# Kernel tuning notes

Measured on AMD Instinct MI355X. Metric: run time of the kernel, lower is better.

## Reference

```python
import math
import jax
import jax.numpy as jnp
from jax import lax

D_MODEL = 1024
BATCH = 8
SEQ = 8192
DEPTH = 2

GRID_W = 64
CTX_LEN = 256
EPS = 1e-6

HY_WIDTH = 384
HY_ORDER = 2
HY_BANDS = 8
HY_FEAT = 1 + 2 * HY_BANDS
HY_FILTER_HIDDEN = 64
HY_FILTER_OUT = 2 * HY_ORDER * HY_WIDTH
HY_MIN_DECAY = -math.log(1e-2) / 1.5
HY_MAX_DECAY = -math.log(1e-2) / 0.3

S5_WIDTH = 384
S5_GROUP = 16
S5_GROUPS = S5_WIDTH // S5_GROUP
S5_STATE = 64
S5_MIN_STEP = 1e-3
S5_MAX_STEP = 1e-1

MLA_HEADS = 8
MLA_NOPE = 64
MLA_ROPE = 32
MLA_V = 64
MLA_Q_LORA = 512
MLA_KV_LORA = 256
MLA_WIDTH = MLA_HEADS * MLA_V
MLA_SCALE = (MLA_NOPE + MLA_ROPE) ** -0.5
ROPE_THETA = 10000.0
Q_BLOCK = 128

FFN_HIDDEN = 2816

N_BRANCH = 3
COL_S5 = 0
COL_KV = COL_S5 + S5_WIDTH
COL_KR = COL_KV + MLA_KV_LORA
COL_Q = COL_KR + MLA_ROPE
COL_HY = COL_Q + MLA_Q_LORA
COL_GATE = COL_HY + (HY_ORDER + 1) * HY_WIDTH
IN_WIDTH = COL_GATE + N_BRANCH * D_MODEL
CTX_SIDE_COLS = COL_Q


def rmsnorm(x, g):
    xf = x.astype(jnp.float32)
    y = xf * lax.rsqrt(jnp.mean(xf * xf, axis=-1, keepdims=True) + EPS)
    return (y * g.astype(jnp.float32)).astype(x.dtype)


def dwconv3(x, w, b):
    xp = jnp.pad(x, ((0, 0), (1, 1), (0, 0)))
    return xp[:, :-2] * w[0] + xp[:, 1:-1] * w[1] + xp[:, 2:] * w[2] + b


def hyena_filters(L, f_w1, f_b1, f_w2, f_b2, f_w3, f_freq, f_decay):
    t = jnp.arange(L, dtype=jnp.float32)[:, None]
    t_norm = t / L
    bands = jnp.arange(1, HY_BANDS + 1, dtype=jnp.float32)
    ang = (2.0 * math.pi / L) * t * bands
    feats = jnp.concatenate([t_norm, jnp.cos(ang), jnp.sin(ang)], axis=-1)
    freq = f_freq.astype(jnp.float32)
    z = jnp.sin(freq * (feats @ f_w1.astype(jnp.float32) + f_b1.astype(jnp.float32)))
    z = jnp.sin(freq * (z @ f_w2.astype(jnp.float32) + f_b2.astype(jnp.float32)))
    h = (z @ f_w3.astype(jnp.float32)) * jnp.exp(-t_norm * jnp.abs(f_decay.astype(jnp.float32)))
    h = h.reshape(L, 2, HY_ORDER, HY_WIDTH)
    h = h / jnp.sum(jnp.abs(h), axis=(0, 1), keepdims=True)
    return h[:, 0], h[:, 1]


def bidir_long_conv(u, hf, hb, bias):
    L = u.shape[1]
    C = u.shape[2]
    taps = jnp.concatenate([hf, jnp.zeros((1, C), hf.dtype), hb[:0:-1]], axis=0)
    u_f = jnp.fft.rfft(u.astype(jnp.float32), n=2 * L, axis=1)
    t_f = jnp.fft.rfft(taps, n=2 * L, axis=0)
    y = jnp.fft.irfft(u_f * t_f[None], n=2 * L, axis=1)[:, :L]
    return (y + u.astype(jnp.float32) * bias.astype(jnp.float32)).astype(u.dtype)


def hyena(p, conv_w, conv_b, hf, hb, bias):
    z = dwconv3(p, conv_w, conv_b)
    parts = jnp.split(z, HY_ORDER + 1, axis=-1)
    u = parts[0]
    for o in range(HY_ORDER):
        u = parts[o + 1] * bidir_long_conv(u, hf[:, o], hb[:, o], bias[o])
    return u


def s5_discretize(lam_re, lam_im, log_step, b_re, b_im):
    lam = lax.complex(lam_re.astype(jnp.float32), lam_im.astype(jnp.float32))
    step = jnp.exp(log_step.astype(jnp.float32))[:, None]
    a_bar = jnp.exp(lam * step)
    b_bar = ((a_bar - 1.0) / lam)[..., None] * lax.complex(b_re.astype(jnp.float32), b_im.astype(jnp.float32))
    return a_bar, b_bar


def _linear_recurrence_combine(left, right):
    a_l, b_l = left
    a_r, b_r = right
    return a_r * a_l, a_r * b_l + b_r


def s5_states(u, a_bar, b_bar, h0):
    L = u.shape[1]
    bu = jnp.einsum('blgc,gnc->blgn', u.astype(jnp.complex64), b_bar)
    if h0 is not None:
        bu = bu.at[:, 0].add(a_bar * h0)
    a = jnp.broadcast_to(a_bar, (1, L) + a_bar.shape)
    _, h = lax.associative_scan(_linear_recurrence_combine, (a, bu), axis=1)
    return h


def s5_readout(h, c_mat):
    return jnp.real(jnp.einsum('blgn,gcn->blgc', h, c_mat))


def s5_glu(y, w_glu):
    y = jax.nn.gelu(y)
    a, g = jnp.split(y @ w_glu.astype(jnp.float32), 2, axis=-1)
    return a * jax.nn.sigmoid(g)


def _flip(s, flip):
    return s[:, ::-1] if flip else s


def s5_branch(u, uc, lam_re, lam_im, log_step, b_re, b_im, c_re, c_im, d_skip, w_glu, with_ctx_out):
    B, L, _ = u.shape
    Lc = uc.shape[1]
    uf = u.astype(jnp.float32)
    ucf = uc.astype(jnp.float32)
    ug = uf.reshape(B, L, S5_GROUPS, S5_GROUP)
    ucg = ucf.reshape(B, Lc, S5_GROUPS, S5_GROUP)
    d32 = d_skip.astype(jnp.float32)
    y = d32 * uf
    yc = d32 * ucf if with_ctx_out else None
    for d in range(2):
        a_bar, b_bar = s5_discretize(lam_re[d], lam_im[d], log_step[d], b_re[d], b_im[d])
        c_mat = lax.complex(c_re[d].astype(jnp.float32), c_im[d].astype(jnp.float32))
        flip = d == 1
        hc = s5_states(_flip(ucg, flip), a_bar, b_bar, None)
        h = s5_states(_flip(ug, flip), a_bar, b_bar, hc[:, -1])
        y = y + _flip(s5_readout(h, c_mat), flip).reshape(B, L, S5_WIDTH)
        if with_ctx_out:
            yc = yc + _flip(s5_readout(hc, c_mat), flip).reshape(B, Lc, S5_WIDTH)
    out = s5_glu(y, w_glu).astype(u.dtype)
    out_c = s5_glu(yc, w_glu).astype(uc.dtype) if with_ctx_out else None
    return out, out_c


def axial_rope_tables(L):
    rows = L // GRID_W
    row = jnp.repeat(jnp.arange(rows, dtype=jnp.float32), GRID_W)
    col = jnp.tile(jnp.arange(GRID_W, dtype=jnp.float32), rows)
    n_ax = MLA_ROPE // 4
    inv = ROPE_THETA ** (-jnp.arange(n_ax, dtype=jnp.float32) / n_ax)
    ang = jnp.concatenate([row[:, None] * inv, col[:, None] * inv], axis=-1)
    return jnp.cos(ang), jnp.sin(ang)


def apply_rope(x, cos, sin):
    half = x.shape[-1] // 2
    x1 = x[..., :half].astype(jnp.float32)
    x2 = x[..., half:].astype(jnp.float32)
    c = cos[None, :, None, :]
    s = sin[None, :, None, :]
    return jnp.concatenate([x1 * c - x2 * s, x1 * s + x2 * c], axis=-1).astype(x.dtype)


def mla_keys_values(p_kv, p_kr, g_kv, w_ukv, rope):
    B, L, _ = p_kv.shape
    kv = (rmsnorm(p_kv, g_kv) @ w_ukv).reshape(B, L, MLA_HEADS, MLA_NOPE + MLA_V)
    k_nope, v = kv[..., :MLA_NOPE], kv[..., MLA_NOPE:]
    k_rope = p_kr[:, :, None, :]
    if rope is not None:
        k_rope = apply_rope(k_rope, rope[0], rope[1])
    k = jnp.concatenate([k_nope, jnp.broadcast_to(k_rope, (B, L, MLA_HEADS, MLA_ROPE))], axis=-1)
    return k, v


def mla_queries(p_q, g_q, w_uq, rope):
    B, L, _ = p_q.shape
    q = (rmsnorm(p_q, g_q) @ w_uq).reshape(B, L, MLA_HEADS, MLA_NOPE + MLA_ROPE)
    q_nope, q_rope = q[..., :MLA_NOPE], q[..., MLA_NOPE:]
    if rope is not None:
        q_rope = apply_rope(q_rope, rope[0], rope[1])
    return jnp.concatenate([q_nope, q_rope], axis=-1) * MLA_SCALE


def attention(q, k, v):
    s = jnp.einsum('bqhd,bkhd->bhqk', q, k, preferred_element_type=jnp.float32)
    p = jax.nn.softmax(s, axis=-1)
    return jnp.einsum('bhqk,bkhd->bqhd', p.astype(v.dtype), v)


def blocked_attention(q, k, v):
    B, L, H, Dk = q.shape
    nb = L // Q_BLOCK
    qb = q.reshape(B, nb, Q_BLOCK, H, Dk).transpose(1, 0, 2, 3, 4)
    ob = lax.map(lambda q_blk: attention(q_blk, k, v), qb)
    return ob.transpose(1, 0, 2, 3, 4).reshape(B, L, H, ob.shape[-1])


def merge_branches(p_gate, y_hy, y_s5, y_mla, w_br_hy, w_br_s5, w_br_mla, w_o):
    g_hy, g_s5, g_mla = jnp.split(jax.nn.sigmoid(p_gate), N_BRANCH, axis=-1)
    merged = g_hy * (y_hy @ w_br_hy) + g_s5 * (y_s5 @ w_br_s5) + g_mla * (y_mla @ w_br_mla)
    return merged @ w_o


def conv_ffn(h, w_up, conv_w, conv_b, w_down):
    a = dwconv3(h @ w_up, conv_w, conv_b)
    u, g = jnp.split(a, 2, axis=-1)
    return (jax.nn.silu(u) * g) @ w_down


def setup_inputs(seed: int = 0) -> dict:
    key = jax.random.key(seed)
    ks = iter(jax.random.split(key, 64))

    def nrm(shape, scale):
        return jax.random.normal(next(ks), shape, jnp.float32) * scale

    def gain(shape):
        return 1.0 + nrm(shape, 0.01)

    D = D_MODEL
    G, N, CG = S5_GROUPS, S5_STATE, S5_GROUP
    HID = HY_FILTER_HIDDEN
    n_idx = jnp.arange(N, dtype=jnp.float32)
    return {
        "x": nrm((BATCH, SEQ, D), 1.0),
        "c": nrm((BATCH, D), 1.0),
        "ctx": nrm((BATCH, CTX_LEN, D), 1.0),
        "c_ctx": nrm((D,), 1.0),
        "w_mod": nrm((DEPTH, D, 6 * D), 0.5 * D ** -0.5),
        "b_mod": nrm((DEPTH, 6 * D), 0.01),
        "norm1_g": gain((DEPTH, D)),
        "norm2_g": gain((DEPTH, D)),
        "w_in": nrm((DEPTH, D, IN_WIDTH), D ** -0.5),
        "hy_conv_w": nrm((DEPTH, 3, (HY_ORDER + 1) * HY_WIDTH), 3 ** -0.5),
        "hy_conv_b": nrm((DEPTH, (HY_ORDER + 1) * HY_WIDTH), 0.01),
        "hy_f_w1": nrm((DEPTH, HY_FEAT, HID), HY_FEAT ** -0.5),
        "hy_f_b1": nrm((DEPTH, HID), 0.1),
        "hy_f_w2": nrm((DEPTH, HID, HID), HID ** -0.5),
        "hy_f_b2": nrm((DEPTH, HID), 0.1),
        "hy_f_w3": nrm((DEPTH, HID, HY_FILTER_OUT), HID ** -0.5),
        "hy_f_freq": 1.0 + nrm((DEPTH, HID), 0.1),
        "hy_f_decay": jax.random.uniform(next(ks), (DEPTH, HY_FILTER_OUT), jnp.float32, HY_MIN_DECAY, HY_MAX_DECAY),
        "hy_bias": nrm((DEPTH, HY_ORDER, HY_WIDTH), 1.0),
        "s5_lam_re": -0.5 + nrm((DEPTH, 2, G, N), 0.01),
        "s5_lam_im": math.pi * n_idx + nrm((DEPTH, 2, G, N), 0.01),
# ... rest of the reference not shown
```

## Files before the change

### kernel.hip

```cpp
#include <hip/hip_runtime.h>
#include <hip/hip_cooperative_groups.h>
#include <cstdio>
namespace cg = cooperative_groups;

typedef _Float16 h16;
typedef _Float16 h16x8 __attribute__((ext_vector_type(8)));
typedef _Float16 h16x4 __attribute__((ext_vector_type(4)));
typedef float f32x4 __attribute__((ext_vector_type(4)));
typedef float f32x16 __attribute__((ext_vector_type(16)));
#define DI __device__ __forceinline__

constexpr int DM = 1024, NBATCH = 8, SEQ = 8192, CTXL = 256, TLAT = 65536, TCTX = 2048, TT = 67584;
constexpr int KEYS = SEQ + CTXL;
constexpr int NTHREADS = 256;
constexpr float EPS = 1e-6f;
constexpr float QSCALE = 0.10206207261596575f * 1.4426950408889634f;

constexpr int LD1 = 1088, LD2 = 2880;
constexpr long WT_WIN = 0, WT_WGATE = WT_WIN + 2432L * LD1, WT_UKV = WT_WGATE + 3072L * LD1, WT_UQ = WT_UKV + 1024L * 256,
               WT_GLU = WT_UQ + 1024L * 512, WT_BRHY = WT_GLU + 768L * 384, WT_BRS5 = WT_BRHY + 1024L * 384,
               WT_BRMLA = WT_BRS5 + 1024L * 384, WT_WO = WT_BRMLA + 1024L * 512, WT_UP = WT_WO + 1024L * LD1,
               WT_DOWN = WT_UP + 5632L * LD1, WT_LAYER = WT_DOWN + 1024L * LD2;
constexpr size_t al256(size_t x) { return (x + 255) / 256 * 256; }
constexpr size_t OFF_WT = 0;
constexpr size_t OFF_H1 = al256(OFF_WT + 2 * WT_LAYER * 2);
constexpr size_t OFF_U = al256(OFF_H1 + (size_t)TT * LD1 * 2);
constexpr size_t OFF_KVLAT = al256(OFF_U + (size_t)TT * 384 * 2);
constexpr size_t OFF_QLAT = al256(OFF_KVLAT + (size_t)TT * 256 * 2);
constexpr size_t OFF_PHY = al256(OFF_QLAT + (size_t)TT * 512 * 2);
constexpr size_t OFF_PHYC = al256(OFF_PHY + (size_t)NBATCH * 1152 * SEQ * 2);
constexpr size_t OFF_Q = al256(OFF_PHYC + (size_t)NBATCH * 1152 * CTXL * 2);
constexpr size_t OFF_K = al256(OFF_Q + (size_t)64 * KEYS * 96 * 2);
constexpr size_t OFF_VT = al256(OFF_K + (size_t)64 * KEYS * 96 * 2);
constexpr size_t OFF_YS5PRE = al256(OFF_VT + (size_t)64 * 64 * KEYS * 2);
constexpr size_t OFF_YHY = al256(OFF_YS5PRE + (size_t)TT * 384 * 2);
constexpr size_t OFF_FILT = al256(OFF_YHY + (size_t)TT * 384 * 2);
constexpr size_t OFF_TAPSC = al256(OFF_FILT + (size_t)768 * 2 * SEQ * 8);
constexpr size_t OFF_E = al256(OFF_TAPSC + (size_t)768 * 2 * CTXL * 4);
constexpr size_t OFF_XC = al256(OFF_E + (size_t)NBATCH * 2 * 24 * 132 * 64 * 8);
constexpr size_t OFF_MOD = al256(OFF_XC + (size_t)TCTX * 1024 * 4);
constexpr size_t OFF_Z2 = al256(OFF_MOD + (size_t)2 * 9 * 6144 * 4);
constexpr size_t OFF_Z2C = al256(OFF_Z2 + (size_t)2 * SEQ * 64 * 4);
constexpr size_t OFF_S5A = al256(OFF_Z2C + (size_t)2 * CTXL * 64 * 4);
constexpr size_t OFF_S5A64 = al256(OFF_S5A + (size_t)2 * 2 * 24 * 64 * 8);
constexpr size_t OFF_S5B = al256(OFF_S5A64 + (size_t)2 * 2 * 24 * 64 * 8);
constexpr size_t OFF_S5C = al256(OFF_S5B + (size_t)2 * 2 * 24 * 64 * 16 * 8);
constexpr size_t OFF_ROPE = al256(OFF_S5C + (size_t)2 * 2 * 24 * 16 * 128 * 2);
constexpr size_t OFF_END = al256(OFF_ROPE + (size_t)SEQ * 16 * 8);
constexpr size_t OFF_YS5 = OFF_U, OFF_YMLA = OFF_QLAT, OFF_MERGED = OFF_Q, OFF_F = OFF_U, OFF_H2 = OFF_H1;
static_assert(OFF_END <= (size_t)1024 * 1024 * 1024, "workspace over 1 GiB");
static_assert(OFF_F + (size_t)TT * LD2 * 2 <= OFF_FILT, "f alias overruns");
static_assert(OFF_MERGED + (size_t)TT * LD1 * 2 <= OFF_VT, "merged alias overruns");

constexpr int SMEM_BYTES = 73728 + 2048;

struct Params {
  const float* in[41];
  float* out;
  char* ws;
  unsigned long long pad_;
};
enum { I_X = 0, I_C, I_CTX, I_CCTX, I_WMOD, I_BMOD, I_N1G, I_N2G, I_WIN, I_HCW, I_HCB, I_FW1, I_FB1, I_FW2, I_FB2, I_FW3, I_FFREQ,
       I_FDECAY, I_HBIAS, I_LAMRE, I_LAMIM, I_LOGSTEP, I_BRE, I_BIM, I_CRE, I_CIM, I_S5D, I_WGLU, I_GQ, I_WUQ, I_GKV, I_WUKV,
       I_WBRHY, I_WBRS5, I_WBRMLA, I_WO, I_WUP, I_FCW, I_FCB, I_WDOWN, I_FINALG };

DI int tidx() { int t = threadIdx.x; asm volatile("" : "+v"(t)); return t; }
DI int opaque_tid() { return tidx(); }
DI float sigmoidf_(float x) { return 1.f / (1.f + __expf(-x)); }
DI float siluf_(float x) { return x / (1.f + __expf(-x)); }
DI float geluf_(float x) { float z = 0.7978845608028654f * (x + 0.044715f * x * x * x); float t = 1.f - 2.f / (1.f + __expf(2.f * z)); return 0.5f * x * (1.f + t); }
DI float wave_sum(float v) { for (int o = 32; o > 0; o >>= 1) v += __shfl_xor(v, o); return v; }
DI float wave_max(float v) { for (int o = 32; o > 0; o >>= 1) v = fmaxf(v, __shfl_xor(v, o)); return v; }
DI void dsincos(double x, double& s, double& c) {
  const double TWO_PI = 6.283185307179586476925287;
  double r = x - TWO_PI * rint(x / TWO_PI);
  double r2 = r * r, ts = r, tc = 1.0; s = r; c = 1.0;
  for (int k = 1; k <= 15; ++k) { tc = -tc * r2 / (double)((2 * k - 1) * (2 * k)); c += tc; ts = -ts * r2 / (double)((2 * k) * (2 * k + 1)); s += ts; }
}
DI float2 twid(float f) { return make_float2(__builtin_amdgcn_cosf(f), __builtin_amdgcn_sinf(f)); }
DI float2 cmul(float2 a, float2 b) { return make_float2(a.x * b.x - a.y * b.y, a.x * b.y + a.y * b.x); }

struct Tok { int b, pos, ctx, mrow; };
DI Tok tokinfo(int t) { Tok k; if (t < TLAT) { k.b = t >> 13; k.pos = t & 8191; k.ctx = 0; k.mrow = k.b; } else { int u = t - TLAT; k.b = u >> 8; k.pos = u & 255; k.ctx = 1; k.mrow = 8; } return k; }

struct Stg { uint4 a0, a1, a2, a3, b0, b1, b2, b3; };
DI void g_load(Stg& s, const h16* __restrict__ A0, const h16* __restrict__ A1, const h16* __restrict__ A2, const h16* __restrict__ A3,
               const h16* __restrict__ Bp, long b32, int k0) {
  s.a0 = *reinterpret_cast<const uint4*>(A0 + k0); s.a1 = *reinterpret_cast<const uint4*>(A1 + k0);
  s.a2 = *reinterpret_cast<const uint4*>(A2 + k0); s.a3 = *reinterpret_cast<const uint4*>(A3 + k0);
  s.b0 = *reinterpret_cast<const uint4*>(Bp + k0); s.b1 = *reinterpret_cast<const uint4*>(Bp + b32 + k0);
  s.b2 = *reinterpret_cast<const uint4*>(Bp + 2 * b32 + k0); s.b3 = *reinterpret_cast<const uint4*>(Bp + 3 * b32 + k0);
}
DI uint4 zsel(uint4 v, bool ok) { return ok ? v : make_uint4(0, 0, 0, 0); }
DI void s_write(char* sw, const Stg& s, int okm) {
  *reinterpret_cast<uint4*>(sw) = zsel(s.a0, okm & 1); *reinterpret_cast<uint4*>(sw + 32 * 128) = zsel(s.a1, okm & 2);
  *reinterpret_cast<uint4*>(sw + 64 * 128) = zsel(s.a2, okm & 4); *reinterpret_cast<uint4*>(sw + 96 * 128) = zsel(s.a3, okm & 8);
  *reinterpret_cast<uint4*>(sw + 16384) = s.b0; *reinterpret_cast<uint4*>(sw + 16384 + 32 * 128) = s.b1; *reinterpret_cast<uint4*>(sw + 16384 + 64 * 128) = s.b2; *reinterpret_cast<uint4*>(sw + 16384 + 96 * 128) = s.b3;
}
#ifndef PROBE_MFMA
#define PROBE_MFMA 0
#endif
#if PROBE_MFMA
DI void mma_step(f32x4 (&acc)[4][4], const char* sa, const char* sb, int o0, int o1, f32x4 (&dmy)[2][4]) {
#else
DI void mma_step(f32x4 (&acc)[4][4], const char* sa, const char* sb, int o0, int o1) {
#endif
#pragma unroll
  for (int ks = 0; ks < 2; ++ks) {
    h16x8 af[4], bf[4];
    const int o = ks ? o1 : o0;
#pragma unroll
    for (int m = 0; m < 4; ++m) af[m] = *reinterpret_cast<const h16x8*>(sa + m * 16 * 128 + o);
#pragma unroll
    for (int n = 0; n < 4; ++n) bf[n] = *reinterpret_cast<const h16x8*>(sb + n * 16 * 128 + o);
#pragma unroll
    for (int m = 0; m < 4; ++m)
#pragma unroll
      for (int n = 0; n < 4; ++n) acc[m][n] = __builtin_amdgcn_mfma_f32_16x16x32_f16(af[m], bf[n], acc[m][n], 0, 0, 0);
#if PROBE_MFMA
#pragma unroll
    for (int m = 0; m < 2; ++m)
#pragma unroll
      for (int n = 0; n < 4; ++n) dmy[m][n] = __builtin_amdgcn_mfma_f32_16x16x32_f16(af[m + 2], bf[n], dmy[m][n], 0, 0, 0);
#endif
  }
}
DI void gemm_kloop_body(f32x4 (&acc)[4][4], const h16* __restrict__ A, long lda, int a_lo, int a_hi,
                   const h16* __restrict__ Bt, long ldb, int K, char* smem, int tid) {
  const int lane = tid & 63, wid = tid >> 6, wr = wid >> 1, wc = wid & 1, fr = lane & 15, fq = lane >> 4;
#if PROBE_MFMA
  f32x4 dmy[2][4];
  for (int m = 0; m < 2; ++m) for (int n = 0; n < 4; ++n) dmy[m][n] = f32x4{0.f, 0.f, 0.f, 0.f};
#define MMA(a, b, c, d, e) mma_step(a, b, c, d, e, dmy)
#else
#define MMA(a, b, c, d, e) mma_step(a, b, c, d, e)
#endif
  Stg s0, s1;
  const int srow = tid >> 3, skc = tid & 7;
  int okm = 0;
  const h16* Ar[4];
#pragma unroll
  for (int i = 0; i < 4; ++i) { const int row = srow + 32 * i; const bool ok = row >= a_lo && row < a_hi; okm |= ok ? (1 << i) : 0;
    const int rc = min(max(row, a_lo), a_hi - 1); Ar[i] = A + (long)rc * lda + skc * 8; }
  const h16* Bp = Bt + (long)srow * ldb + skc * 8;
  const long b32 = 32 * ldb;
  char* sw = smem + srow * 128 + ((skc ^ ((srow >> 1) & 7)) << 4);
  const char* sra = smem + (wr * 64 + fr) * 128; const char* srb = smem + 16384 + (wc * 64 + fr) * 128;
  const int o0 = (fq ^ ((fr >> 1) & 7)) << 4, o1 = ((4 + fq) ^ ((fr >> 1) & 7)) << 4;
  const int nk = K >> 6;
  g_load(s0, Ar[0], Ar[1], Ar[2], Ar[3], Bp, b32, 0); g_load(s1, Ar[0], Ar[1], Ar[2], Ar[3], Bp, b32, 64);
  s_write(sw, s0, okm); __syncthreads();
  for (int kt = 0; kt + 2 < nk; kt += 2) {
    g_load(s0, Ar[0], Ar[1], Ar[2], Ar[3], Bp, b32, (kt + 2) << 6);
    __builtin_amdgcn_sched_barrier(0);
    MMA(acc, sra, srb, o0, o1);
    __builtin_amdgcn_sched_barrier(0);
    s_write(sw + 32768, s1, okm);
    __syncthreads();
    g_load(s1, Ar[0], Ar[1], Ar[2], Ar[3], Bp, b32, (kt + 3) << 6);
    __builtin_amdgcn_sched_barrier(0);
    MMA(acc, sra + 32768, srb + 32768, o0, o1);
    __builtin_amdgcn_sched_barrier(0);
    s_write(sw, s0, okm);
    __syncthreads();
  }
  MMA(acc, sra, srb, o0, o1);
  s_write(sw + 32768, s1, okm);
  __syncthreads();
  MMA(acc, sra + 32768, srb + 32768, o0, o1);
  __syncthreads();
#if PROBE_MFMA
  { float z = 0.f; asm volatile("" : "+v"(z)); for (int m = 0; m < 2; ++m) for (int n = 0; n < 4; ++n) acc[m][n] += dmy[m][n] * z; }
#endif
#undef MMA
}
#ifndef PROBE_KLOOP
#define PROBE_KLOOP 0
#endif
DI void gemm_kloop(f32x4 (&acc)[4][4], const h16* __restrict__ A, long lda, int a_lo, int a_hi,
                   const h16* __restrict__ Bt, long ldb, int K, char* smem, int tid) {
  gemm_kloop_body(acc, A, lda, a_lo, a_hi, Bt, ldb, K, smem, tid);
}
struct TileWalk { int lb, nlb, m0, Mx, NT, nfull; };
DI TileWalk tw_init(int MT, int NT) { TileWalk w; w.lb = blockIdx.x >> 3; w.nlb = gridDim.x >> 3; w.Mx = MT >> 3; w.m0 = (blockIdx.x & 7) * w.Mx; w.NT = NT; w.nfull = (w.Mx >> 3) * 8 * NT; return w; }
DI int tw_count(const TileWalk& w) { return w.Mx * w.NT; }
DI void tw_decode(const TileWalk& w, int idx, int& mt, int& nt) {
  if (idx < w.nfull) { const int mg = idx / (8 * w.NT), r = idx % (8 * w.NT); nt = r >> 3; mt = w.m0 + mg * 8 + (r & 7); }
  else { const int rem = w.Mx & 7, r = idx - w.nfull; nt = r / rem; mt = w.m0 + (w.Mx & ~7) + r % rem; }
}
DI void stage_acc(const f32x4 (&acc)[4][4], float* Zs, int tid) {
  const int lane = tid & 63, wid = tid >> 6, wr = wid >> 1, wc = wid & 1, fr = lane & 15, fq = lane >> 4;
#pragma unroll
  for (int m = 0; m < 4; ++m)
#pragma unroll
    for (int n = 0; n < 4; ++n)
#pragma unroll
      for (int j = 0; j < 4; ++j) Zs[(wr * 64 + m * 16 + fq * 4 + j) * 132 + wc * 64 + n * 16 + fr] = acc[m][n][j];
  __syncthreads();
}
DI void stage_acc_t(const f32x4 (&acc)[4][4], float* Zs, int tid) {
  const int lane = tid & 63, wid = tid >> 6, wr = wid >> 1, wc = wid & 1, fr = lane & 15, fq = lane >> 4;
#pragma unroll
  for (int m = 0; m < 4; ++m)
#pragma unroll
    for (int n = 0; n < 4; ++n)
      *reinterpret_cast<float4*>(Zs + (wc * 64 + n * 16 + fr) * 132 + wr * 64 + m * 16 + fq * 4) = make_float4(acc[m][n][0], acc[m][n][1], acc[m][n][2], acc[m][n][3]);
  __syncthreads();
}
DI void copy_out_f16(const float* Zs, h16* __restrict__ dst, long row0, long ld, int cb, int tid) {
#pragma unroll
  for (int it = 0; it < 8; ++it) {
    const int chunk = it * 256 + tid, row = chunk >> 4, c8 = (chunk & 15) * 8;
    const float4 x0 = *reinterpret_cast<const float4*>(Zs + row * 132 + c8), x1 = *reinterpret_cast<const float4*>(Zs + row * 132 + c8 + 4);
    h16x8 o; o[0] = (h16)x0.x; o[1] = (h16)x0.y; o[2] = (h16)x0.z; o[3] = (h16)x0.w; o[4] = (h16)x1.x; o[5] = (h16)x1.y; o[6] = (h16)x1.z; o[7] = (h16)x1.w;
    *reinterpret_cast<h16x8*>(dst + (row0 + row) * ld + cb + c8) = o;
  }
}
DI void acc_zero(f32x4 (&acc)[4][4]) {
#pragma unroll
  for (int m = 0; m < 4; ++m)
#pragma unroll
    for (int n = 0; n < 4; ++n) acc[m][n] = f32x4{0.f, 0.f, 0.f, 0.f};
}
DI void row_rms(const h16* __restrict__ A, long lda, int K, float* rs) {
  const int tid = tidx(), row = tid >> 1, half = tid & 1;
  const h16* p = A + (long)row * lda + half * (K >> 1);
  float ss = 0.f;
  for (int k = 0; k < (K >> 1); k += 8) {
    h16x8 v = *reinterpret_cast<const h16x8*>(p + k);
#pragma unroll
    for (int j = 0; j < 8; ++j) { float f = (float)v[j]; ss += f * f; }
  }
  ss += __shfl_xor(ss, 1);
  if (half == 0) rs[row] = rsqrtf(ss / (float)K + EPS);
}
DI int map_interleave(int n, int half) { int tile = n >> 7, r = n & 127, sub = r >> 4, fr = r & 15; int j = tile * 64 + (sub >> 1) * 16 + fr; return (sub & 1) ? half + j : j; }
DI int map_col(int mat, int n) {
  switch (mat) {
    case 0: if (n < 640) return n; if (n < 2304) return n + 32; if (n < 2336) return n - 2304 + 640; return -1;
    case 1: return 2336 + n;
    case 3: { int h = n >> 7, j = n & 127; return j < 96 ? h * 96 + j : -1; }
    case 4: return map_interleave(n, 384);
    case 9: return map_interleave(n, 2816);
    default: return n;
  }
}
struct MatDesc { const float* src; const float* scale; long dst; int K, Nmy, Nsrc, ld; };
DI MatDesc get_mat(const Params& P, int layer, int mat) {
  MatDesc d; d.scale = nullptr;
  d.ld = (mat == 0 || mat == 1 || mat == 8 || mat == 9) ? LD1 : 0;
  switch (mat) {
    case 0: d.src = P.in[I_WIN] + (long)layer * 1024 * 5408; d.dst = WT_WIN; d.K = 1024; d.Nmy = 2432; d.Nsrc = 5408; break;
    case 1: d.src = P.in[I_WIN] + (long)layer * 1024 * 5408; d.dst = WT_WGATE; d.K = 1024; d.Nmy = 3072; d.Nsrc = 5408; break;
    case 2: d.src = P.in[I_WUKV] + (long)layer * 256 * 1024; d.dst = WT_UKV; d.K = 256; d.Nmy = 1024; d.Nsrc = 1024; d.scale = P.in[I_GKV] + layer * 256; break;
    case 3: d.src = P.in[I_WUQ] + (long)layer * 512 * 768; d.dst = WT_UQ; d.K = 512; d.Nmy = 1024; d.Nsrc = 768; d.scale = P.in[I_GQ] + layer * 512; break;
    case 4: d.src = P.in[I_WGLU] + (long)layer * 384 * 768; d.dst = WT_GLU; d.K = 384; d.Nmy = 768; d.Nsrc = 768; break;
    case 5: d.src = P.in[I_WBRHY] + (long)layer * 384 * 1024; d.dst = WT_BRHY; d.K = 384; d.Nmy = 1024; d.Nsrc = 1024; break;
    case 6: d.src = P.in[I_WBRS5] + (long)layer * 384 * 1024; d.dst = WT_BRS5; d.K = 384; d.Nmy = 1024; d.Nsrc = 1024; break;
    case 7: d.src = P.in[I_WBRMLA] + (long)layer * 512 * 1024; d.dst = WT_BRMLA; d.K = 512; d.Nmy = 1024; d.Nsrc = 1024; break;
    case 8: d.src = P.in[I_WO] + (long)layer * 1024 * 1024; d.dst = WT_WO; d.K = 1024; d.Nmy = 1024; d.Nsrc = 1024; break;
    case 9: d.src = P.in[I_WUP] + (long)layer * 1024 * 5632; d.dst = WT_UP; d.K = 1024; d.Nmy = 5632; d.Nsrc = 5632; break;
    default: d.src = P.in[I_WDOWN] + (long)layer * 2816 * 1024; d.dst = WT_DOWN; d.K = 2816; d.Nmy = 1024; d.Nsrc = 1024; d.ld = LD2; break;
  }
  if (d.ld == 0) d.ld = d.K;
  return d;
}
constexpr int WT_TILES_PER_LAYER = 608 + 768 + 64 + 128 + 72 + 96 + 96 + 128 + 256 + 1408 + 704;
DI void item_wt(const Params& P, int item, char* smem) {
  const int layer = item / WT_TILES_PER_LAYER; int r = item % WT_TILES_PER_LAYER;
  const int cnt[11] = {608, 768, 64, 128, 72, 96, 96, 128, 256, 1408, 704};
  int mat = 0;
#pragma unroll
  for (int i = 0; i < 10; ++i) { if (mat == i && r >= cnt[i]) { r -= cnt[i]; mat = i + 1; } }
  MatDesc d = get_mat(P, layer, mat);
  const int kt = d.K >> 6, n0 = (r / kt) * 64, k0 = (r % kt) * 64;
  float* tile = reinterpret_cast<float*>(smem);
  h16* dst = reinterpret_cast<h16*>(P.ws + OFF_WT) + (long)layer * WT_LAYER + d.dst;
  const int tid = tidx(), lx = tid & 63, ly = tid >> 6;
  const int sc = map_col(mat, n0 + lx);
#pragma unroll 4
  for (int i = 0; i < 16; ++i) { int kk = i * 4 + ly; tile[kk * 65 + lx] = sc >= 0 ? d.src[(long)(k0 + kk) * d.Nsrc + sc] : 0.f; }
  __syncthreads();
  const float s = d.scale ? d.scale[k0 + lx] : 1.f;
#pragma unroll 4
  for (int i = 0; i < 16; ++i) { int nn = i * 4 + ly; dst[(long)(n0 + nn) * d.ld + k0 + lx] = (h16)(tile[lx * 65 + nn] * s); }
  __syncthreads();
}
DI void item_mod(const Params& P, int item, char* smem) {
  const int layer = item / 96, n0 = (item % 96) * 64;
  float* s = reinterpret_cast<float*>(smem);
  float* part = s + 9 * 1024;
  const int tid = tidx(), lane = tid & 63, wid = tid >> 6;
  for (int i = tid; i < 9 * 1024; i += NTHREADS) { float v = i < 8192 ? P.in[I_C][i] : P.in[I_CCTX][i - 8192]; s[i] = siluf_(v); }
  __syncthreads();
  const float* w = P.in[I_WMOD] + (long)layer * 1024 * 6144 + n0 + lane;
  float acc[9];
#pragma unroll
  for (int r = 0; r < 9; ++r) acc[r] = 0.f;
  for (int k = wid * 256; k < wid * 256 + 256; ++k) {
    const float wv = w[(long)k * 6144];
#pragma unroll
    for (int r = 0; r < 9; ++r) acc[r] += s[r * 1024 + k] * wv;
  }
#pragma unroll
  for (int r = 0; r < 9; ++r) part[(wid * 9 + r) * 64 + lane] = acc[r];
  __syncthreads();
  float* mod = reinterpret_cast<float*>(P.ws + OFF_MOD) + (long)layer * 9 * 6144;
  for (int i = tid; i < 9 * 64; i += NTHREADS) {
    const int r = i >> 6, c = i & 63;
    mod[r * 6144 + n0 + c] = part[(0 * 9 + r) * 64 + c] + part[(1 * 9 + r) * 64 + c] + part[(2 * 9 + r) * 64 + c] + part[(3 * 9 + r) * 64 + c] + P.in[I_BMOD][layer * 6144 + n0 + c];
  }
  __syncthreads();
}
DI void item_hymlp(const Params& P, int item, char* smem) {
  const int layer = item / 132; int r = item % 132;
  const int isc = r >= 128; const int Lf = isc ? CTXL : SEQ; const int t0 = (isc ? r - 128 : r) * 64;
  float* z1 = reinterpret_cast<float*>(smem);
  const int tid = tidx(), tl = tid >> 2, h0 = (tid & 3) * 16; const int t = t0 + tl;
  const float* w1 = P.in[I_FW1] + layer * 17 * 64; const float* b1 = P.in[I_FB1] + layer * 64;
  const float* w2 = P.in[I_FW2] + layer * 64 * 64; const float* b2 = P.in[I_FB2] + layer * 64; const float* fq = P.in[I_FFREQ] + layer * 64;
  float feat[17]; feat[0] = (float)t / (float)Lf;
#pragma unroll
  for (int k = 1; k <= 8; ++k) { float rev = (float)((t * k) % Lf) / (float)Lf; feat[k] = __builtin_amdgcn_cosf(rev); feat[8 + k] = __builtin_amdgcn_sinf(rev); }
#pragma unroll 4
  for (int j = 0; j < 16; ++j) {
    const int h = h0 + j; float a = b1[h];
#pragma unroll
    for (int f = 0; f < 17; ++f) a += feat[f] * w1[f * 64 + h];
    z1[tl * 65 + h] = __sinf(fq[h] * a);
  }
  __syncthreads();
  float* z2 = isc ? reinterpret_cast<float*>(P.ws + OFF_Z2C) + (long)layer * CTXL * 64 : reinterpret_cast<float*>(P.ws + OFF_Z2) + (long)layer * SEQ * 64;
  float a2[16];
#pragma unroll
  for (int j = 0; j < 16; ++j) a2[j] = b2[h0 + j];
  for (int k = 0; k < 64; ++k) {
    const float zv = z1[tl * 65 + k];
#pragma unroll
    for (int j = 0; j < 16; ++j) a2[j] += zv * w2[k * 64 + h0 + j];
  }
#pragma unroll
  for (int j = 0; j < 16; ++j) z2[(long)t * 64 + h0 + j] = __sinf(fq[h0 + j] * a2[j]);
  __syncthreads();
}
DI void item_s5disc(const Params& P, int item) {
  const int layer = item / 12, dir = (item % 12) / 6, gb = item % 6;
  const int tid = tidx(), g = gb * 4 + (tid >> 6), n = tid & 63;
  const int ld = layer * 2 + dir; const long gi = (long)ld * 24 + g;
  const double lre = P.in[I_LAMRE][gi * 64 + n], lim = P.in[I_LAMIM][gi * 64 + n];
  const double step = exp((double)P.in[I_LOGSTEP][gi]);
  double sn, cs; dsincos(lim * step, sn, cs);
// ... 549 lines not shown
    mx = fmaxf(mx, __shfl_xor(mx, 32));
    const float mnew = fmaxf(m_run, mx);
    const float alpha = __builtin_amdgcn_exp2f(m_run - mnew);
    m_run = mnew;
    float rsum = 0.f;
#pragma unroll
    for (int r = 0; r < 16; ++r) { p0[r] = __builtin_amdgcn_exp2f(p0[r] - mnew); rsum += p0[r]; }
#pragma unroll
    for (int r = 0; r < 16; ++r) { p1[r] = __builtin_amdgcn_exp2f(p1[r] - mnew); rsum += p1[r]; }
    l_run = l_run * alpha + rsum;
    if (__any(alpha != 1.f)) {
#pragma unroll
      for (int r = 0; r < 16; ++r) { o0[r] *= alpha; o1[r] *= alpha; }
    }
#pragma unroll
    for (int kb = 0; kb < 2; ++kb)
#pragma unroll
      for (int s = 0; s < 2; ++s) {
        h16x8 pf;
#pragma unroll
        for (int e = 0; e < 8; ++e) pf[e] = (h16)(kb ? p1[8 * s + e] : p0[8 * s + e]);
        const int koff = (32 * kb + 16 * s + 4 * hi) * 2;
        {
          const h16x4 lo = *reinterpret_cast<const h16x4*>(vs + r32 * 136 + koff), hh = *reinterpret_cast<const h16x4*>(vs + r32 * 136 + koff + 16);
          const h16x8 af = __builtin_shufflevector(lo, hh, 0, 1, 2, 3, 4, 5, 6, 7);
          o0 = __builtin_amdgcn_mfma_f32_32x32x16_f16(af, pf, o0, 0, 0, 0);
        }
        {
          const h16x4 lo = *reinterpret_cast<const h16x4*>(vs + (32 + r32) * 136 + koff), hh = *reinterpret_cast<const h16x4*>(vs + (32 + r32) * 136 + koff + 16);
          const h16x8 af = __builtin_shufflevector(lo, hh, 0, 1, 2, 3, 4, 5, 6, 7);
          o1 = __builtin_amdgcn_mfma_f32_32x32x16_f16(af, pf, o1, 0, 0, 0);
        }
      }
    if (j + 1 < ntiles) swrite((j + 1) & 1);
    __syncthreads();
  }
  const float lt = l_run + __shfl_xor(l_run, 32);
  const float inv = 1.f / lt;
  const int b = bh >> 3, hd = bh & 7; const int q = q0 + wid * 32 + r32;
  const long tok = q < SEQ ? (long)b * SEQ + q : (long)TLAT + b * CTXL + (q - SEQ);
  h16* yr = reinterpret_cast<h16*>(P.ws + OFF_YMLA) + tok * 512 + hd * 64;
#pragma unroll
  for (int g = 0; g < 4; ++g) {
    h16x4 a, c;
#pragma unroll
    for (int e = 0; e < 4; ++e) { a[e] = (h16)(o0[4 * g + e] * inv); c[e] = (h16)(o1[4 * g + e] * inv); }
    *reinterpret_cast<h16x4*>(yr + 8 * g + 4 * hi) = a;
    *reinterpret_cast<h16x4*>(yr + 32 + 8 * g + 4 * hi) = c;
  }
}
DI void item_s5_pass3(const Params& P, int layer, int b, int g, int ck, char* smem) {
  const int lane = tidx() & 63, wid = tidx() >> 6, fr = lane & 15, fq = lane >> 4;
  float* us = reinterpret_cast<float*>(smem + wid * 12800); char* Hs = smem + wid * 12800 + 4096;
  const int tokbase = ck < 4 ? TLAT + b * CTXL + ck * 64 : b * SEQ + (ck - 4) * 64;
  s5_stage_u(reinterpret_cast<const h16*>(P.ws + OFF_U), tokbase, g, us);
  __syncthreads();
  f32x4 yacc[4];
#pragma unroll
  for (int i = 0; i < 4; ++i) yacc[i] = f32x4{0.f, 0.f, 0.f, 0.f};
#pragma unroll
  for (int dir = 0; dir < 2; ++dir) {
    const long gi = (long)(layer * 2 + dir) * 24 + g;
    const float2 a = reinterpret_cast<const float2*>(P.ws + OFF_S5A)[gi * 64 + lane];
    const float2 a64 = reinterpret_cast<const float2*>(P.ws + OFF_S5A64)[gi * 64 + lane];
    const float2* Bb = reinterpret_cast<const float2*>(P.ws + OFF_S5B) + (gi * 64 + lane) * 16;
    float bre[16], bim[16];
#pragma unroll
    for (int c = 0; c < 16; ++c) { const float2 v = Bb[c]; bre[c] = v.x; bim[c] = v.y; }
    const int si = ck < 4 ? (dir ? 3 - ck : ck) : 4 + (dir ? 127 - (ck - 4) : ck - 4);
    const float2* Ep = reinterpret_cast<const float2*>(P.ws + OFF_E) + ((long)((b * 2 + dir) * 24 + g) * 132) * 64 + lane;
    float hr = 0.f, hi = 0.f;
#pragma unroll 16
    for (int i = 0; i < si; ++i) { const float2 e = Ep[(long)i * 64]; const float nr = a64.x * hr - a64.y * hi + e.x, ni = a64.x * hi + a64.y * hr + e.y; hr = nr; hi = ni; }
    const h16* Ct = reinterpret_cast<const h16*>(P.ws + OFF_S5C) + gi * 16 * 128 + fr * 128 + fq * 8;
    h16x8 cf[4];
#pragma unroll
    for (int ks = 0; ks < 4; ++ks) cf[ks] = *reinterpret_cast<const h16x8*>(Ct + ks * 32);
#pragma unroll
    for (int half = 0; half < 2; ++half) {
#pragma unroll 4
      for (int s = 0; s < 32; ++s) {
        const int step = half * 32 + s; const int tau = dir ? 63 - step : step;
        const float4* up = reinterpret_cast<const float4*>(us + tau * 16);
        float br = 0.f, bi = 0.f;
#pragma unroll
        for (int q = 0; q < 4; ++q) { const float4 u = up[q];
          br += bre[q * 4] * u.x + bre[q * 4 + 1] * u.y + bre[q * 4 + 2] * u.z + bre[q * 4 + 3] * u.w;
          bi += bim[q * 4] * u.x + bim[q * 4 + 1] * u.y + bim[q * 4 + 2] * u.z + bim[q * 4 + 3] * u.w; }
        const float nr = a.x * hr - a.y * hi + br, ni = a.x * hi + a.y * hr + bi; hr = nr; hi = ni;
        h16* hrow = reinterpret_cast<h16*>(Hs + (tau & 31) * 272);
        hrow[lane] = (h16)hr; hrow[64 + lane] = (h16)hi;
      }
      __syncthreads();
      const int tb = dir ? 1 - half : half;
#pragma unroll
      for (int sb2 = 0; sb2 < 2; ++sb2)
#pragma unroll
        for (int ks = 0; ks < 4; ++ks) {
          const h16x8 bf = *reinterpret_cast<const h16x8*>(Hs + (sb2 * 16 + fr) * 272 + (ks * 32 + fq * 8) * 2);
          yacc[tb * 2 + sb2] = __builtin_amdgcn_mfma_f32_16x16x32_f16(cf[ks], bf, yacc[tb * 2 + sb2], 0, 0, 0);
        }
      __syncthreads();
    }
  }
  const float* dsk = P.in[I_S5D] + layer * 384 + g * 16 + fq * 4;
  h16* Y = reinterpret_cast<h16*>(P.ws + OFF_YS5PRE);
#pragma unroll
  for (int sbi = 0; sbi < 4; ++sbi) {
    const int tl = sbi * 16 + fr; h16x4 o;
#pragma unroll
    for (int j = 0; j < 4; ++j) o[j] = (h16)geluf_(yacc[sbi][j] + dsk[j] * us[tl * 16 + fq * 4 + j]);
    *reinterpret_cast<h16x4*>(Y + (long)(tokbase + tl) * 384 + g * 16 + fq * 4) = o;
  }
  __syncthreads();
}
DI void phase_mix2(const Params& P, int layer, char* smem) {
  if ((gridDim.x & 7) == 0) {
    const int xcd = blockIdx.x & 7, li = blockIdx.x >> 3, nloc = gridDim.x >> 3;
    for (int k = li; k < 512; k += nloc) item_attn(P, xcd + 8 * (k >> 6), (k & 63) * 128, 0, KEYS / 64, smem);
  } else {
    for (int k = blockIdx.x; k < 4096; k += gridDim.x) item_attn(P, k >> 6, (k & 63) * 128, 0, KEYS / 64, smem);
  }
  const int n_actx = layer == 0 ? 128 : 0;
  const int nck = layer == 0 ? 132 : 128;
  const int n_s5 = NBATCH * 24 * nck / 4;
  for (int it = blockIdx.x; it < n_actx + n_s5; it += gridDim.x) {
    if (it < n_actx) { item_attn(P, it >> 1, SEQ + (it & 1) * 128, SEQ, CTXL / 64, smem); continue; }
    const int w = (it - n_actx) * 4 + (tidx() >> 6);
    const int ck = w % nck + (layer == 0 ? 0 : 4); const int r = w / nck;
    item_s5_pass3(P, layer, r / 24, r % 24, ck, smem);
  }
}
DI void phase_glu(const Params& P, int layer, char* smem) {
  const int tid = tidx(), lane = tid & 63, wid = tid >> 6, wr = wid >> 1, wc = wid & 1, fr = lane & 15, fq = lane >> 4;
  const h16* A = reinterpret_cast<const h16*>(P.ws + OFF_YS5PRE);
  const h16* W = reinterpret_cast<const h16*>(P.ws + OFF_WT) + (long)layer * WT_LAYER + WT_GLU;
  h16* Y = reinterpret_cast<h16*>(P.ws + OFF_YS5);
  const int MT = (layer == 0 ? TT : TLAT) / 128;
  const TileWalk tw = tw_init(MT, 6);
  for (int tile = tw.lb; tile < tw_count(tw); tile += tw.nlb) {
    int mt, nt; tw_decode(tw, tile, mt, nt);
    f32x4 acc[4][4]; acc_zero(acc);
    gemm_kloop(acc, A + (long)mt * 128 * 384, 384, 0, 128, W + (long)nt * 128 * 384, 384, 384, smem, opaque_tid());
#pragma unroll
    for (int m = 0; m < 4; ++m)
#pragma unroll
      for (int np = 0; np < 2; ++np)
#pragma unroll
        for (int j = 0; j < 4; ++j) {
          const int row = mt * 128 + wr * 64 + m * 16 + fq * 4 + j, col = nt * 64 + wc * 32 + np * 16 + fr;
          Y[(long)row * 384 + col] = (h16)(acc[m][2 * np][j] * sigmoidf_(acc[m][2 * np + 1][j]));
        }
  }
}
DI void phase_merge(const Params& P, int layer, char* smem) {
  const h16* H = reinterpret_cast<const h16*>(P.ws + OFF_H1);
  const h16* WL = reinterpret_cast<const h16*>(P.ws + OFF_WT) + (long)layer * WT_LAYER;
  h16* Mg = reinterpret_cast<h16*>(P.ws + OFF_MERGED);
  const int MT = (layer == 0 ? TT : TLAT) / 128;
  const TileWalk tw = tw_init(MT, 8);
  for (int tile = tw.lb; tile < tw_count(tw); tile += tw.nlb) {
    int mt, nt; tw_decode(tw, tile, mt, nt);
    h16* Tmp = reinterpret_cast<h16*>(P.ws + OFF_YS5PRE) + (long)blockIdx.x * 16384;
#pragma unroll 1
    for (int br = 0; br < 3; ++br) {
      const h16* Ab; const h16* Wb; int Kb;
      if (br == 0) { Ab = reinterpret_cast<const h16*>(P.ws + OFF_YHY) + (long)mt * 128 * 384; Wb = WL + WT_BRHY + (long)nt * 128 * 384; Kb = 384; }
      else if (br == 1) { Ab = reinterpret_cast<const h16*>(P.ws + OFF_YS5) + (long)mt * 128 * 384; Wb = WL + WT_BRS5 + (long)nt * 128 * 384; Kb = 384; }
      else { Ab = reinterpret_cast<const h16*>(P.ws + OFF_YMLA) + (long)mt * 128 * 512; Wb = WL + WT_BRMLA + (long)nt * 128 * 512; Kb = 512; }
      {
        f32x4 acc[4][4]; acc_zero(acc);
        gemm_kloop(acc, Ab, Kb, 0, 128, Wb, Kb, Kb, smem, opaque_tid());
        const int tid = tidx();
#pragma unroll
        for (int m = 0; m < 4; ++m)
#pragma unroll
          for (int n = 0; n < 4; ++n) {
            h16x4 o; o[0] = (h16)acc[m][n][0]; o[1] = (h16)acc[m][n][1]; o[2] = (h16)acc[m][n][2]; o[3] = (h16)acc[m][n][3];
            *reinterpret_cast<h16x4*>(Tmp + ((m * 4 + n) * 256 + tid) * 4) = o;
          }
      }
      f32x4 acc[4][4]; acc_zero(acc);
      gemm_kloop(acc, H + (long)mt * 128 * LD1, LD1, 0, 128, WL + WT_WGATE + (long)(br * 1024 + nt * 128) * LD1, LD1, 1024, smem, opaque_tid());
      const int tid = tidx(), lane = tid & 63, wid = tid >> 6, wr = wid >> 1, wc = wid & 1, fr = lane & 15, fq = lane >> 4;
#pragma unroll
      for (int m = 0; m < 4; ++m)
#pragma unroll
        for (int n = 0; n < 4; ++n) {
          const h16x4 bv = *reinterpret_cast<const h16x4*>(Tmp + ((m * 4 + n) * 256 + tid) * 4);
#pragma unroll
          for (int j = 0; j < 4; ++j) {
            h16* dst = Mg + (long)(mt * 128 + wr * 64 + m * 16 + fq * 4 + j) * LD1 + nt * 128 + wc * 64 + n * 16 + fr;
            const float prev = br == 0 ? 0.f : (float)*dst;
            *dst = (h16)(prev + sigmoidf_(acc[m][n][j]) * (float)bv[j]);
          }
          __builtin_amdgcn_sched_barrier(0);
        }
    }
  }
}
DI void phase_resid(const Params& P, int layer, int stage_src, size_t a_off, int K, long w_off, int gate_idx, char* smem) {
  const int tid = tidx(), lane = tid & 63, wid = tid >> 6, wr = wid >> 1, wc = wid & 1, fr = lane & 15, fq = lane >> 4;
  const h16* A = reinterpret_cast<const h16*>(P.ws + a_off);
  const h16* W = reinterpret_cast<const h16*>(P.ws + OFF_WT) + (long)layer * WT_LAYER + w_off;
  const float* mod = reinterpret_cast<const float*>(P.ws + OFF_MOD) + (long)layer * 9 * 6144 + gate_idx * 1024;
  const int MT = (layer == 0 ? TT : TLAT) / 128;
  const TileWalk tw = tw_init(MT, 8);
  for (int tile = tw.lb; tile < tw_count(tw); tile += tw.nlb) {
    int mt, nt; tw_decode(tw, tile, mt, nt);
    f32x4 acc[4][4]; acc_zero(acc);
    const int ld = K == 1024 ? LD1 : LD2;
    gemm_kloop(acc, A + (long)mt * 128 * ld, ld, 0, 128, W + (long)nt * 128 * ld, ld, K, smem, opaque_tid());
    const Tok tk = tokinfo(mt * 128);
    float* Zs = reinterpret_cast<float*>(smem);
    const int t2 = tidx();
    stage_acc(acc, Zs, t2);
    const int c4 = (t2 & 31) * 4;
    const float4 g4 = *reinterpret_cast<const float4*>(mod + tk.mrow * 6144 + nt * 128 + c4);
#pragma unroll 4
    for (int it = 0; it < 16; ++it) {
      const int row = it * 8 + (t2 >> 5); const int t = mt * 128 + row;
      const float4 a4 = *reinterpret_cast<const float4*>(Zs + row * 132 + c4);
      const float4 x4 = *reinterpret_cast<const float4*>(xrow_src(P, stage_src, t) + nt * 128 + c4);
      *reinterpret_cast<float4*>(xrow_dst(P, t) + nt * 128 + c4) = make_float4(x4.x + g4.x * a4.x, x4.y + g4.y * a4.y, x4.z + g4.z * a4.z, x4.w + g4.w * a4.w);
    }
    __syncthreads();
  }
}
DI void phase_ffn_up(const Params& P, int layer, char* smem) {
  const int tid = tidx(), lane = tid & 63, wid = tid >> 6, wr = wid >> 1, wc = wid & 1, fr = lane & 15, fq = lane >> 4;
  const h16* H = reinterpret_cast<const h16*>(P.ws + OFF_H2);
  const h16* W = reinterpret_cast<const h16*>(P.ws + OFF_WT) + (long)layer * WT_LAYER + WT_UP;
  h16* F = reinterpret_cast<h16*>(P.ws + OFF_F);
  const float* cw = P.in[I_FCW] + (long)layer * 3 * 5632; const float* cb = P.in[I_FCB] + (long)layer * 5632;
  float* Zs = reinterpret_cast<float*>(smem);
  const int n_mt = 8 * 66 + (layer == 0 ? 8 * 3 : 0);
  const TileWalk tw = tw_init(n_mt, 44);
  for (int tile = tw.lb; tile < tw_count(tw); tile += tw.nlb) {
    int mi, nt; tw_decode(tw, tile, mi, nt);
    int seq0, Ls, ti;
    if (mi < 528) { seq0 = (mi / 66) * SEQ; Ls = SEQ; ti = mi % 66; } else { const int u = mi - 528; seq0 = TLAT + (u / 3) * CTXL; Ls = CTXL; ti = u % 3; }
    const int p0 = ti * 126 - 1;
    const int a_lo = ti == 0 ? 1 : 0, a_hi = min(128, Ls - p0);
    const int nout = min(126, Ls - ti * 126);
    f32x4 acc[4][4]; acc_zero(acc);
    gemm_kloop(acc, H + ((long)seq0 + p0) * LD1, LD1, a_lo, a_hi, W + (long)nt * 128 * LD1, LD1, 1024, smem, opaque_tid());
#pragma unroll
    for (int m = 0; m < 4; ++m)
#pragma unroll
      for (int n = 0; n < 4; ++n)
#pragma unroll
        for (int j = 0; j < 4; ++j) Zs[(wr * 64 + m * 16 + fq * 4 + j) * 132 + wc * 64 + n * 16 + fr] = acc[m][n][j];
    __syncthreads();
    {
      const int jc = tid & 63, rg = tid >> 6;
      const int ucol = (jc >> 5) * 64 + ((jc >> 4) & 1) * 32 + (jc & 15), gcol = ucol + 16;
      const int cu = nt * 64 + jc, cg = 2816 + cu;
      const float wu0 = cw[cu], wu1 = cw[5632 + cu], wu2 = cw[2 * 5632 + cu], bu = cb[cu];
      const float wg0 = cw[cg], wg1 = cw[5632 + cg], wg2 = cw[2 * 5632 + cg], bg = cb[cg];
      for (int r = 1 + rg; r <= nout; r += 4) {
        const float au = wu0 * Zs[(r - 1) * 132 + ucol] + wu1 * Zs[r * 132 + ucol] + wu2 * Zs[(r + 1) * 132 + ucol] + bu;
        const float ag = wg0 * Zs[(r - 1) * 132 + gcol] + wg1 * Zs[r * 132 + gcol] + wg2 * Zs[(r + 1) * 132 + gcol] + bg;
        F[((long)seq0 + p0 + r) * LD2 + cu] = (h16)(siluf_(au) * ag);
      }
    }
    __syncthreads();
  }
}
DI void phase_norm2(const Params& P, int layer) { normmod_rows(P, layer, 1, 1, layer == 0 ? TT : TLAT, blockIdx.x, gridDim.x); }

constexpr int N_PHASES = 22;
#ifndef PROBE_REPEAT
#define PROBE_REPEAT 0u
#endif
template <int PH> DI void run_phase_t(const Params& P, char* smem) {
  asm volatile("" ::: "memory");
  if constexpr (PH == 0) phase_prologue(P, smem);
  else if constexpr (PH == 21) phase_final(P);
  else {
    constexpr int layer = (PH - 1) / 10, s = (PH - 1) % 10;
    if constexpr (s == 0) phase_norm1(P, layer, smem);
    else if constexpr (s == 1) phase_gemm_in(P, layer, smem);
    else if constexpr (s == 2) phase_mix1(P, layer, smem);
    else if constexpr (s == 3) phase_mix2(P, layer, smem);
    else if constexpr (s == 4) phase_glu(P, layer, smem);
    else if constexpr (s == 5) phase_merge(P, layer, smem);
    else if constexpr (s == 6) phase_resid(P, layer, layer, OFF_MERGED, 1024, WT_WO, 2, smem);
    else if constexpr (s == 7) phase_norm2(P, layer);
    else if constexpr (s == 8) phase_ffn_up(P, layer, smem);
    else phase_resid(P, layer, 1, OFF_F, 2816, WT_DOWN, 5, smem);
  }
}
DI void run_phase(const Params& P, int ph, char* smem) {
  switch (ph) {
#define RP(i) case i: run_phase_t<i>(P, smem); break;
    RP(0) RP(1) RP(2) RP(3) RP(4) RP(5) RP(6) RP(7) RP(8) RP(9) RP(10) RP(11) RP(12) RP(13) RP(14) RP(15) RP(16) RP(17) RP(18) RP(19) RP(20) RP(21)
#undef RP
    default: break;
  }
}
#ifndef MULTI_LAUNCH
#define MULTI_LAUNCH 0
#endif
__global__ void __launch_bounds__(NTHREADS, 2) fwd_megakernel(Params P) {
  extern __shared__ __attribute__((aligned(16))) char smem[];
  cg::grid_group grid = cg::this_grid();
#define RP(i) run_phase_t<i>(P, smem); grid.sync(); if constexpr ((PROBE_REPEAT >> i) & 1) { run_phase_t<i>(P, smem); grid.sync(); }
  RP(0) RP(1) RP(2) RP(3) RP(4) RP(5) RP(6) RP(7) RP(8) RP(9) RP(10) RP(11) RP(12) RP(13) RP(14) RP(15) RP(16) RP(17) RP(18) RP(19) RP(20)
#undef RP
  run_phase_t<21>(P, smem);
}
#if MULTI_LAUNCH
__global__ void __launch_bounds__(NTHREADS, 2) fwd_phase_kernel(Params P, int ph) {
  extern __shared__ __attribute__((aligned(16))) char smem[];
  run_phase(P, ph, smem);
}
#endif

extern "C" void kernel_launch(void* const* d_in, const int* in_sizes, int n_in, void* d_out, int out_size, void* d_ws, size_t ws_size,
                              hipStream_t stream) {
  static int grid_blocks = 0;
  if (!grid_blocks) {
    int dev = 0, cus = 0, per_cu = 0;
    (void)hipGetDevice(&dev);
    (void)hipDeviceGetAttribute(&cus, hipDeviceAttributeMultiprocessorCount, dev);
    (void)hipFuncSetAttribute((const void*)fwd_megakernel, hipFuncAttributeMaxDynamicSharedMemorySize, SMEM_BYTES);
#if MULTI_LAUNCH
    (void)hipFuncSetAttribute((const void*)fwd_phase_kernel, hipFuncAttributeMaxDynamicSharedMemorySize, SMEM_BYTES);
#endif
    (void)hipOccupancyMaxActiveBlocksPerMultiprocessor(&per_cu, fwd_megakernel, NTHREADS, SMEM_BYTES);
    if (per_cu > 2) per_cu = 2;
    if (per_cu < 1) per_cu = 1;
#ifdef PROBE_FORCE2
    per_cu = 2;
#endif
    grid_blocks = cus * per_cu;
    if (ws_size < OFF_END) fprintf(stderr, "workspace too small: %zu < %zu\n", ws_size, (size_t)OFF_END);
  }
  Params p{};
  for (int i = 0; i < 41; ++i) p.in[i] = (const float*)d_in[i];
  p.out = (float*)d_out; p.ws = (char*)d_ws; p.pad_ = 0;
#if MULTI_LAUNCH
  for (int ph = 0; ph < N_PHASES; ++ph) hipLaunchKernelGGL(fwd_phase_kernel, dim3(grid_blocks), dim3(NTHREADS), SMEM_BYTES, stream, p, ph);
#else
  void* args[] = {&p};
  hipError_t e = hipLaunchCooperativeKernel((void*)fwd_megakernel, dim3(grid_blocks), dim3(NTHREADS), args, SMEM_BYTES, stream);
  if (e != hipSuccess) fprintf(stderr, "cooperative launch failed: %s (grid %d)\n", hipGetErrorString(e), grid_blocks);
#endif
}
```

Measured before the change: 19.28 ms.

## Replace cooperative grid.sync with hierarchical per-XCD atomic barrier

```diff
diff --git a/kernel.hip b/kernel.hip
--- a/kernel.hip
+++ b/kernel.hip
@@ -46,7 +46,8 @@
 constexpr size_t OFF_S5B = al256(OFF_S5A64 + (size_t)2 * 2 * 24 * 64 * 8);
 constexpr size_t OFF_S5C = al256(OFF_S5B + (size_t)2 * 2 * 24 * 64 * 16 * 8);
 constexpr size_t OFF_ROPE = al256(OFF_S5C + (size_t)2 * 2 * 24 * 16 * 128 * 2);
-constexpr size_t OFF_END = al256(OFF_ROPE + (size_t)SEQ * 16 * 8);
+constexpr size_t OFF_BAR = al256(OFF_ROPE + (size_t)SEQ * 16 * 8);
+constexpr size_t OFF_END = al256(OFF_BAR + (size_t)3456 * 4);
 constexpr size_t OFF_YS5 = OFF_U, OFF_YMLA = OFF_QLAT, OFF_MERGED = OFF_Q, OFF_F = OFF_U, OFF_H2 = OFF_H1;
 static_assert(OFF_END <= (size_t)1024 * 1024 * 1024, "workspace over 1 GiB");
 static_assert(OFF_F + (size_t)TT * LD2 * 2 <= OFF_FILT, "f alias overruns");
@@ -1202,12 +1203,81 @@
 #ifndef MULTI_LAUNCH
 #define MULTI_LAUNCH 0
 #endif
+#define XB_TMO      128
+#define XB_XCNT(j)  (256  + 64 * (j))
+#define XB_XSUB(j)  (1280 + 64 * (j))
+#define XB_XGEN(j)  (2304 + 64 * (j))
+#define XB_TOP      3328
+#define XB_TOPGEN   3392
+#define XCD_BAR_WORDS 3456
+#define XB_SPIN_CAP (1u << 22)
+#define LAS __attribute__((address_space(3)))
+DI unsigned xb_ld(unsigned* p)              { return __hip_atomic_load(p, __ATOMIC_RELAXED, __HIP_MEMORY_SCOPE_AGENT); }
+DI unsigned xb_add(unsigned* p, unsigned v) { return __hip_atomic_fetch_add(p, v, __ATOMIC_RELAXED, __HIP_MEMORY_SCOPE_AGENT); }
+DI unsigned xb_xcc_id() { return (unsigned)__builtin_amdgcn_s_getreg((3 << 11) | 20) & 0xFu; }
+#define XB_SPIN(cond, bar) do { unsigned _sp = 0; while (cond) { __builtin_amdgcn_s_sleep(1); \
+    if ((++_sp & 255u) == 0u) { if (xb_ld(&(bar)[XB_TMO])) break; if (_sp > XB_SPIN_CAP) { atomicAdd(&(bar)[XB_TMO], 1u); break; } } } } while (0)
+struct XcdBarrier { unsigned* bar; unsigned x; volatile LAS unsigned* st; };
+DI XcdBarrier xcd_barrier_post(unsigned* bar, volatile LAS unsigned* st) {
+  XcdBarrier b; b.bar = bar; b.x = xb_xcc_id(); b.st = st;
+  if (threadIdx.x == 0) (void)xb_add(&bar[XB_XCNT(b.x)], 1u);
+  return b;
+}
+DI void xcd_barrier_complete(unsigned* bar, unsigned x, unsigned& nloc, unsigned& nx) {
+  const unsigned G = gridDim.x * gridDim.y * gridDim.z;
+  unsigned sum, cnt, mine, sp = 0u;
+  for (;;) {
+    sum = 0u; cnt = 0u; mine = 0u;
+#pragma unroll
+    for (unsigned j = 0; j < 16; ++j) { const unsigned c = xb_ld(&bar[XB_XCNT(j)]); sum += c; cnt += (c > 0u) ? 1u : 0u; mine = (j == x) ? c : mine; }
+    if (sum == G) break;
+    __builtin_amdgcn_s_sleep(1);
+    if ((++sp & 255u) == 0u) { if (xb_ld(&bar[XB_TMO])) break; if (sp > XB_SPIN_CAP) { atomicAdd(&bar[XB_TMO], 1u); break; } }
+  }
+  nloc = mine > 0u ? mine : 1u; nx = cnt > 0u ? cnt : 1u;
+}
+DI void xcd_barrier(const XcdBarrier& b) {
+  asm volatile("s_waitcnt vmcnt(0)" ::: "memory");
+  __syncthreads();
+  if (threadIdx.x == 0) {
+    unsigned* bar = b.bar;
+    __builtin_amdgcn_s_waitcnt(0);
+    unsigned nloc = b.st[0], nx = b.st[1];
+    if (nloc == 0u) { xcd_barrier_complete(bar, b.x, nloc, nx); b.st[0] = nloc; b.st[1] = nx; }
+    const unsigned old = xb_add(&bar[XB_XSUB(b.x)], 1u);
+    const unsigned gen = old / nloc;
+    if (old + 1u == (gen + 1u) * nloc) {
+      __builtin_amdgcn_fence(__ATOMIC_RELEASE, "agent");
+      asm volatile("s_waitcnt vmcnt(0)" ::: "memory");
+      const unsigned og = xb_add(&bar[XB_TOP], 1u);
+      const unsigned tg = og / nx;
+      if (og + 1u == (tg + 1u) * nx) xb_add(&bar[XB_TOPGEN], 1u);
+      else XB_SPIN(xb_ld(&bar[XB_TOPGEN]) == tg, bar);
+      __builtin_amdgcn_fence(__ATOMIC_ACQUIRE, "agent");
+      xb_add(&bar[XB_XGEN(b.x)], 1u);
+      asm volatile("s_waitcnt vmcnt(0)" ::: "memory");
+    } else {
+      XB_SPIN(xb_ld(&bar[XB_XGEN(b.x)]) == gen, bar);
+      __builtin_amdgcn_fence(__ATOMIC_ACQUIRE, "agent");
+      asm volatile("s_waitcnt vmcnt(0)" ::: "memory");
+    }
+  }
+  __syncthreads();
+}
 __global__ void __launch_bounds__(NTHREADS, 2) fwd_megakernel(Params P) {
   extern __shared__ __attribute__((aligned(16))) char smem[];
   cg::grid_group grid = cg::this_grid();
-#define RP(i) run_phase_t<i>(P, smem); grid.sync(); if constexpr ((PROBE_REPEAT >> i) & 1) { run_phase_t<i>(P, smem); grid.sync(); }
-  RP(0) RP(1) RP(2) RP(3) RP(4) RP(5) RP(6) RP(7) RP(8) RP(9) RP(10) RP(11) RP(12) RP(13) RP(14) RP(15) RP(16) RP(17) RP(18) RP(19) RP(20)
+  volatile LAS unsigned* st = (volatile LAS unsigned*)(smem + SMEM_BYTES - 16);
+  if (threadIdx.x == 0) { st[0] = 0u; st[1] = 0u; st[2] = 0u; st[3] = 0u; }
+  __syncthreads();
+  const XcdBarrier xb = xcd_barrier_post(reinterpret_cast<unsigned*>(P.ws + OFF_BAR), st);
+  run_phase_t<0>(P, smem); grid.sync();
+#define RP(i) run_phase_t<i>(P, smem); xcd_barrier(xb); if constexpr ((PROBE_REPEAT >> i) & 1) { run_phase_t<i>(P, smem); xcd_barrier(xb); }
+  RP(1) RP(2) RP(3) RP(4) RP(5) RP(6) RP(7) RP(8) RP(9) RP(10) RP(11) RP(12) RP(13) RP(14) RP(15) RP(16) RP(17) RP(18) RP(19) RP(20)
 #undef RP
+#ifdef PROBE_SYNC
+  for (int i = 0; i < PROBE_SYNC; ++i) xcd_barrier(xb);
+#endif
   run_phase_t<21>(P, smem);
 }
 #if MULTI_LAUNCH
@@ -1243,6 +1313,7 @@
 #if MULTI_LAUNCH
   for (int ph = 0; ph < N_PHASES; ++ph) hipLaunchKernelGGL(fwd_phase_kernel, dim3(grid_blocks), dim3(NTHREADS), SMEM_BYTES, stream, p, ph);
 #else
+  (void)hipMemsetAsync((char*)d_ws + OFF_BAR, 0, XCD_BAR_WORDS * 4, stream);
   void* args[] = {&p};
   hipError_t e = hipLaunchCooperativeKernel((void*)fwd_megakernel, dim3(grid_blocks), dim3(NTHREADS), args, SMEM_BYTES, stream);
   if (e != hipSuccess) fprintf(stderr, "cooperative launch failed: %s (grid %d)\n", hipGetErrorString(e), grid_blocks);
```

Result: faster. 18.63 ms (-3.4%).
